# Kernel optimization log

Measured on AMD Instinct MI355X. Metric: run time of the kernel, lower is better.

## Reference

```python
"""Hybrid bidirectional encoder trunk (DEPTH layers), run on two request groups with shared weights.

Each layer: h = RMSNorm(x); one combined input projection of h is partitioned into three parallel
head groups: (A) a multi-scale centred pooling mixer (4 channel groups, windows 2/4/8/16),
(B) bidirectional grouped-query self-attention with per-head RMS-normalised q/k and 2-D axial rotary
positions on a GRID_W-wide token grid, swept in 128-query blocks, and (C) 4-head cross-attention into
256 memory tokens. Every group has its own SiLU gate path from the same projection. Gated group outputs
are concatenated, passed through one output projection, RMS-normalised (sandwich norm) and added to x.

Inputs:  x_prompt (BATCH, SEQ, D_MODEL), x_sample (DEC_BATCH, DEC_SEQ, D_MODEL),
         mem_prompt (BATCH, 256, D_MODEL), mem_sample (DEC_BATCH, 256, D_MODEL), per-layer stacked weights.
Outputs: (y_prompt (BATCH, SEQ, D_MODEL), y_sample (DEC_BATCH, DEC_SEQ, D_MODEL)).
"""
import jax, jax.numpy as jnp
from jax import lax
import numpy as np

D_MODEL = 1024
BATCH = 16
SEQ = 2048
DEPTH = 2
DEC_BATCH = 4
DEC_SEQ = 4096

GRID_W = 64
N_MEM = 256
HEAD_DIM = 64
N_HEADS = 8
N_KV_HEADS = 2
ATTN_W = N_HEADS * HEAD_DIM
KV_W = N_KV_HEADS * HEAD_DIM
POOL_W = 256
POOL_WINDOWS = (2, 4, 8, 16)
POOL_GROUP = POOL_W // len(POOL_WINDOWS)
N_XHEADS = 4
XATTN_W = N_XHEADS * HEAD_DIM
MIX_W = POOL_W + ATTN_W + XATTN_W
IN_W = 2 * POOL_W + 2 * ATTN_W + 2 * KV_W + 2 * XATTN_W
Q_BLOCK = 128
ROPE_THETA = 10000.0
ROPE_PAIRS = HEAD_DIM // 4
EPS = 1e-6


def rms_norm(x, g):
    xf = x.astype(jnp.float32)
    y = xf * lax.rsqrt(jnp.mean(xf * xf, axis=-1, keepdims=True) + EPS)
    return (y * g.astype(jnp.float32)).astype(x.dtype)


def axial_rope(T):
    rows = T // GRID_W
    row = jnp.repeat(jnp.arange(rows), GRID_W).astype(jnp.float32)
    col = jnp.tile(jnp.arange(GRID_W), rows).astype(jnp.float32)
    freqs = ROPE_THETA ** (-jnp.arange(ROPE_PAIRS, dtype=jnp.float32) / ROPE_PAIRS)
    ang = jnp.stack([row[:, None] * freqs, col[:, None] * freqs], axis=1)
    return jnp.cos(ang), jnp.sin(ang)


def apply_rope(x, cos, sin):
    B, T, H, D = x.shape
    xr = x.astype(jnp.float32).reshape(B, T, H, 2, 2, ROPE_PAIRS)
    a, b = xr[..., 0, :], xr[..., 1, :]
    c, s = cos[None, :, None], sin[None, :, None]
    out = jnp.stack([a * c - b * s, b * c + a * s], axis=-2)
    return out.reshape(B, T, H, D).astype(x.dtype)


def multiscale_pool(u, pool_w, pool_scale):
    B, T, _ = u.shape
    uf = u.astype(jnp.float32)
    cs = jnp.concatenate([jnp.zeros((B, 1, POOL_W), jnp.float32), jnp.cumsum(uf, axis=1)], axis=1)
    t = jnp.arange(T)
    outs = []
    for g, w in enumerate(POOL_WINDOWS):
        lo = jnp.clip(t - w // 2, 0, T)
        hi = jnp.clip(t + w - w // 2, 0, T)
        sl = slice(g * POOL_GROUP, (g + 1) * POOL_GROUP)
        csg = cs[:, :, sl]
        cnt = (hi - lo).astype(jnp.float32)[None, :, None]
        mean = (jnp.take(csg, hi, axis=1) - jnp.take(csg, lo, axis=1)) / cnt
        d = (mean - uf[:, :, sl]).astype(u.dtype)
        outs.append(jnp.einsum('btc,cd->btd', d, pool_w[g]))
    return jnp.concatenate(outs, axis=-1) * pool_scale


def block_self_attention(q, k, v):
    B, T, H, D = q.shape
    G = H // N_KV_HEADS
    nb = T // Q_BLOCK
    qb = q.reshape(B, nb, Q_BLOCK, N_KV_HEADS, G, D).transpose(1, 0, 2, 3, 4, 5)
    scale = D ** -0.5

    def one_block(qblk):
        s = jnp.einsum('bqkgd,bskd->bkgqs', qblk, k, preferred_element_type=jnp.float32) * scale
        p = jax.nn.softmax(s, axis=-1)
        return jnp.einsum('bkgqs,bskd->bqkgd', p.astype(v.dtype), v)

    o = lax.map(one_block, qb)
    return o.transpose(1, 0, 2, 3, 4, 5).reshape(B, T, H * D)


def memory_attention(q, k, v):
    B, T, XH, D = q.shape
    s = jnp.einsum('bthd,bmhd->bhtm', q, k, preferred_element_type=jnp.float32) * (D ** -0.5)
    p = jax.nn.softmax(s, axis=-1)
    return jnp.einsum('bhtm,bmhd->bthd', p.astype(v.dtype), v).reshape(B, T, XH * D)


SPLITS = [int(i) for i in np.cumsum([POOL_W, POOL_W, ATTN_W, KV_W, KV_W, ATTN_W, XATTN_W])]


def hybrid_layer(x, mem, cos, sin, norm_pre, norm_post, w_in, pool_w, pool_scale,
                 q_norm, k_norm, mem_norm, w_mem_kv, w_out):
    B, T, _ = x.shape
    h = rms_norm(x, norm_pre)
    z = jnp.einsum('btd,de->bte', h, w_in)
    u_pool, g_pool, q, k, v, g_attn, q_x, g_x = jnp.split(z, SPLITS, axis=-1)

    pool_out = multiscale_pool(u_pool, pool_w, pool_scale) * jax.nn.silu(g_pool)

    q = apply_rope(rms_norm(q.reshape(B, T, N_HEADS, HEAD_DIM), q_norm), cos, sin)
    k = apply_rope(rms_norm(k.reshape(B, T, N_KV_HEADS, HEAD_DIM), k_norm), cos, sin)
    v = v.reshape(B, T, N_KV_HEADS, HEAD_DIM)
    attn_out = block_self_attention(q, k, v) * jax.nn.silu(g_attn)

    mh = rms_norm(mem, mem_norm)
    kv_m = jnp.einsum('bmd,de->bme', mh, w_mem_kv)
    k_m, v_m = jnp.split(kv_m, [XATTN_W], axis=-1)
    M = mem.shape[1]
    x_out = memory_attention(q_x.reshape(B, T, N_XHEADS, HEAD_DIM),
                             k_m.reshape(B, M, N_XHEADS, HEAD_DIM),
                             v_m.reshape(B, M, N_XHEADS, HEAD_DIM)) * jax.nn.silu(g_x)

    mix = jnp.concatenate([pool_out, attn_out, x_out], axis=-1)
    y = jnp.einsum('bte,ed->btd', mix, w_out)
    return x + rms_norm(y, norm_post)


def run_trunk(x, mem, norm_pre, norm_post, w_in, pool_w, pool_scale,
              q_norm, k_norm, mem_norm, w_mem_kv, w_out):
    cos, sin = axial_rope(x.shape[1])
    for l in range(DEPTH):
        x = hybrid_layer(x, mem, cos, sin, norm_pre[l], norm_post[l], w_in[l], pool_w[l], pool_scale[l],
                         q_norm[l], k_norm[l], mem_norm[l], w_mem_kv[l], w_out[l])
    return x


def setup_inputs(seed: int = 0) -> dict:
    key = jax.random.key(seed)
    ks = jax.random.split(key, 16)
    f32 = jnp.float32

    def gain(k, shape):
        return 1.0 + 0.02 * jax.random.normal(k, shape, f32)

    return {
        "x_prompt": jax.random.normal(ks[0], (BATCH, SEQ, D_MODEL), f32),
        "x_sample": jax.random.normal(ks[1], (DEC_BATCH, DEC_SEQ, D_MODEL), f32),
        "mem_prompt": jax.random.normal(ks[2], (BATCH, N_MEM, D_MODEL), f32),
        "mem_sample": jax.random.normal(ks[3], (DEC_BATCH, N_MEM, D_MODEL), f32),
        "norm_pre": gain(ks[4], (DEPTH, D_MODEL)),
        "norm_post": gain(ks[5], (DEPTH, D_MODEL)),
        "w_in": jax.random.normal(ks[6], (DEPTH, D_MODEL, IN_W), f32) * D_MODEL ** -0.5,
        "pool_w": jax.random.normal(ks[7], (DEPTH, len(POOL_WINDOWS), POOL_GROUP, POOL_GROUP), f32) * POOL_GROUP ** -0.5,
        "pool_scale": 1.0 + 0.1 * jax.random.normal(ks[8], (DEPTH, POOL_W), f32),
        "q_norm": gain(ks[9], (DEPTH, HEAD_DIM)),
        "k_norm": gain(ks[10], (DEPTH, HEAD_DIM)),
        "mem_norm": gain(ks[11], (DEPTH, D_MODEL)),
        "w_mem_kv": jax.random.normal(ks[12], (DEPTH, D_MODEL, 2 * XATTN_W), f32) * D_MODEL ** -0.5,
        "w_out": jax.random.normal(ks[13], (DEPTH, MIX_W, D_MODEL), f32) * MIX_W ** -0.5,
    }


def reference(x_prompt, x_sample, mem_prompt, mem_sample, norm_pre, norm_post, w_in, pool_w, pool_scale,
              q_norm, k_norm, mem_norm, w_mem_kv, w_out):
    y_prompt = run_trunk(x_prompt, mem_prompt, norm_pre, norm_post, w_in, pool_w, pool_scale,
                         q_norm, k_norm, mem_norm, w_mem_kv, w_out)
    y_sample = run_trunk(x_sample, mem_sample, norm_pre, norm_post, w_in, pool_w, pool_scale,
                         q_norm, k_norm, mem_norm, w_mem_kv, w_out)
    return (y_prompt, y_sample)
```

## Files before the change

kernel.hip:

```cpp
#include <hip/hip_runtime.h>
#include <hip/hip_cooperative_groups.h>
#include <stdint.h>
#include <cstdio>
namespace cg = cooperative_groups;

typedef unsigned short bf16_t;
typedef short bf16x8 __attribute__((ext_vector_type(8)));
typedef float f32x4 __attribute__((ext_vector_type(4)));
typedef float f32x16 __attribute__((ext_vector_type(16)));
typedef unsigned u32x4 __attribute__((ext_vector_type(4)));
typedef unsigned u32x2 __attribute__((ext_vector_type(2)));
typedef __bf16 bf16x2_t __attribute__((ext_vector_type(2)));
typedef float f32x2_t __attribute__((ext_vector_type(2)));
#define DI __device__ __forceinline__

constexpr int NTOK = 49152;
constexpr int NPROMPT = 32768;
constexpr int DM = 1024;
constexpr int INW = 2304;
constexpr int NMEMTOK = 5120;
constexpr int DEPTH = 2;
constexpr float EPS = 1e-6f;
constexpr float L2E = 1.4426950408889634f;

constexpr size_t OFF_H    = 0;
constexpr size_t OFF_Z    = OFF_H + (size_t)NTOK * DM * 2;
constexpr size_t OFF_VT   = OFF_Z + (size_t)NTOK * INW * 2;
constexpr size_t OFF_MIX  = OFF_VT + (size_t)NTOK * 128 * 2;
constexpr size_t OFF_WIN  = OFF_MIX + (size_t)NTOK * DM * 2;
constexpr size_t OFF_WOUT = OFF_WIN + (size_t)DEPTH * INW * DM * 2;
constexpr size_t OFF_WMEM = OFF_WOUT + (size_t)DEPTH * DM * DM * 2;
constexpr size_t OFF_PW   = OFF_WMEM + (size_t)DEPTH * 512 * DM * 2;
constexpr size_t OFF_MH   = OFF_PW + (size_t)DEPTH * 4 * 64 * 64 * 2;
constexpr size_t OFF_KM   = OFF_MH + (size_t)DEPTH * NMEMTOK * DM * 2;
constexpr size_t OFF_VMT  = OFF_KM + (size_t)DEPTH * NMEMTOK * 256 * 2;
constexpr size_t OFF_ROPE = OFF_VMT + (size_t)DEPTH * NMEMTOK * 256 * 2;
constexpr size_t OFF_BAR  = OFF_ROPE + 64 * 16 * 2 * 4;
constexpr size_t BAR_BYTES = 3456 * 4;
constexpr size_t WS_TOTAL = OFF_BAR + BAR_BYTES;

struct Params {
    const float* x_prompt; const float* x_sample; const float* mem_prompt; const float* mem_sample;
    const float* norm_pre; const float* norm_post; const float* w_in; const float* pool_w; const float* pool_scale;
    const float* q_norm; const float* k_norm; const float* mem_norm; const float* w_mem_kv; const float* w_out;
    float* out; unsigned char* ws;
    int phase_begin; int phase_end;
};

DI unsigned pk_bf16(float a, float b) {
    f32x2_t v = {a, b};
    bf16x2_t r = __builtin_convertvector(v, bf16x2_t);
    return __builtin_bit_cast(unsigned, r);
}
DI int opaque_tid() { int t = threadIdx.x; asm volatile("" : "+v"(t)); return t; }
DI void lds_barrier() { asm volatile("s_waitcnt lgkmcnt(0)\n\ts_barrier" ::: "memory"); }
DI float bflo(unsigned u) { return __uint_as_float(u << 16); }
DI float bfhi(unsigned u) { return __uint_as_float(u & 0xffff0000u); }
template <int CTRL> DI float dppf(float v) { return __uint_as_float(__builtin_amdgcn_update_dpp(0u, __float_as_uint(v), CTRL, 0xf, 0xf, true)); }
DI float x16_add(float v) { auto r = __builtin_amdgcn_permlane16_swap(__float_as_uint(v), __float_as_uint(v), false, false); return __uint_as_float(r[0]) + __uint_as_float(r[1]); }
DI float x32_add(float v) { auto r = __builtin_amdgcn_permlane32_swap(__float_as_uint(v), __float_as_uint(v), false, false); return __uint_as_float(r[0]) + __uint_as_float(r[1]); }
DI float x16_max(float v) { auto r = __builtin_amdgcn_permlane16_swap(__float_as_uint(v), __float_as_uint(v), false, false); return fmaxf(__uint_as_float(r[0]), __uint_as_float(r[1])); }
DI float x32_max(float v) { auto r = __builtin_amdgcn_permlane32_swap(__float_as_uint(v), __float_as_uint(v), false, false); return fmaxf(__uint_as_float(r[0]), __uint_as_float(r[1])); }
DI float wave_sum(float v) {
    v += dppf<0xB1>(v); v += dppf<0x4E>(v); v += dppf<0x141>(v); v += dppf<0x140>(v);
    v = x16_add(v); v = x32_add(v);
    return v;
}
DI float wave_max(float v) {
    v = fmaxf(v, dppf<0xB1>(v)); v = fmaxf(v, dppf<0x4E>(v)); v = fmaxf(v, dppf<0x141>(v)); v = fmaxf(v, dppf<0x140>(v));
    v = x16_max(v); v = x32_max(v);
    return v;
}
DI float xhalf_max(float v) {
    auto r = __builtin_amdgcn_permlane32_swap(__float_as_uint(v), __float_as_uint(v), false, false);
    return fmaxf(__uint_as_float(r[0]), __uint_as_float(r[1]));
}
DI float silu_f(float x) { return x * __builtin_amdgcn_rcpf(1.0f + __builtin_amdgcn_exp2f(-x * L2E)); }
DI f32x4 mfma16(bf16x8 a, bf16x8 b, f32x4 c) { return __builtin_amdgcn_mfma_f32_16x16x32_bf16(a, b, c, 0, 0, 0); }
DI f32x16 mfma32(bf16x8 a, bf16x8 b, f32x16 c) { return __builtin_amdgcn_mfma_f32_32x32x16_bf16(a, b, c, 0, 0, 0); }

DI void transpose_tile(const float* __restrict__ src, int ldn, bf16_t* __restrict__ dst, int ldk, int k0, int n0, unsigned char* smem) {
    float* tile = (float*)smem;
    const int tid = opaque_tid();
    __syncthreads();
#pragma unroll
    for (int i = 0; i < 2; ++i) {
        const int id = tid + 512 * i, r = id >> 4, c4 = id & 15;
        const f32x4 v = *(const f32x4*)(src + (size_t)(k0 + r) * ldn + n0 + c4 * 4);
        tile[r * 65 + c4 * 4 + 0] = v[0]; tile[r * 65 + c4 * 4 + 1] = v[1]; tile[r * 65 + c4 * 4 + 2] = v[2]; tile[r * 65 + c4 * 4 + 3] = v[3];
    }
    __syncthreads();
    {
        const int n = tid >> 3, kc = tid & 7;
        float v[8];
#pragma unroll
        for (int j = 0; j < 8; ++j) v[j] = tile[(kc * 8 + j) * 65 + n];
        u32x4 o; o.x = pk_bf16(v[0], v[1]); o.y = pk_bf16(v[2], v[3]); o.z = pk_bf16(v[4], v[5]); o.w = pk_bf16(v[6], v[7]);
        *(u32x4*)(dst + (size_t)(n0 + n) * ldk + k0 + kc * 8) = o;
    }
}

struct RowIn { f32x4 v[4]; };
DI RowIn rms_row_load(const float* __restrict__ src, int lane) {
    RowIn r;
#pragma unroll
    for (int j = 0; j < 4; ++j) r.v[j] = *(const f32x4*)(src + j * 256 + lane * 4);
    return r;
}
DI void rms_row_finish(const RowIn& in, const float* __restrict__ g, bf16_t* __restrict__ dst, int lane) {
    f32x4 v[4]; float ss = 0.f;
#pragma unroll
    for (int j = 0; j < 4; ++j) { v[j] = in.v[j]; ss += v[j][0] * v[j][0] + v[j][1] * v[j][1] + v[j][2] * v[j][2] + v[j][3] * v[j][3]; }
    ss = wave_sum(ss);
    const float r = rsqrtf(ss * (1.0f / 1024.0f) + EPS);
#pragma unroll
    for (int j = 0; j < 4; ++j) {
        const f32x4 gg = *(const f32x4*)(g + j * 256 + lane * 4);
        u32x2 o; o.x = pk_bf16(v[j][0] * r * gg[0], v[j][1] * r * gg[1]); o.y = pk_bf16(v[j][2] * r * gg[2], v[j][3] * r * gg[3]);
        *(u32x2*)(dst + j * 256 + lane * 4) = o;
    }
}

DI void rope_entry(int idx, float* table) {
    const int n = idx >> 4, pp = idx & 15;
    double fd = 1.0;
    for (int i = 0; i < pp; ++i) fd *= 0.5623413251903491;
    const float f = (float)fd;
    const float a = (float)n * f;
    double r = (double)a;
    const double k = rint(r * 0.15915494309189535);
    r -= k * 6.283185307179586;
    const double r2 = r * r;
    double sn = r, cs = 1.0, ts = r, tc = 1.0;
    for (int i = 1; i <= 16; ++i) {
        tc = -tc * r2 / (double)((2 * i - 1) * (2 * i));
        ts = -ts * r2 / (double)((2 * i) * (2 * i + 1));
        cs += tc; sn += ts;
    }
    table[idx * 2] = (float)cs; table[idx * 2 + 1] = (float)sn;
}

struct EpiArgs {
    bf16_t* C;
    bf16_t* VT;
    const float* qn; const float* kn; const float* rope;
};

DI int g8_lds_byte(int r, int c) { const int st = (r >> 4) * 2 + (c >> 5), rr = r & 15, cc = c & 31, ob = rr * 64 + cc * 2; return st * 1024 + (ob ^ (((ob >> 9) & 1) << 5)); }
DI void g8_stage_rc(int b, int& R, int& C) { const int st = b >> 10, sb = b & 1023, swz = sb ^ (((sb >> 9) & 1) << 5); R = (st >> 1) * 16 + (swz >> 6); C = (st & 1) * 32 + ((swz & 63) >> 1); }

template <int MODE>
DI void gemm_tile(const bf16_t* __restrict__ A, const bf16_t* __restrict__ Bt, int m0, int n0, const EpiArgs& e, unsigned char* smem) {
    constexpr int K = 1024, BK = 64, HALF = 128, HTB = 16384, nt = K / BK;
    const int tid = opaque_tid(), lane = tid & 63, wave = tid >> 6;
    const int wr = wave >> 2, wc = wave & 3, fr = lane & 15, fq = lane >> 4;
    int sR0, sC0, sR1, sC1;
    g8_stage_rc(tid * 16, sR0, sC0); g8_stage_rc(tid * 16 + 8192, sR1, sC1);
    const unsigned so0b = (unsigned)(sR0 * K + sC0) * 2u, so1b = (unsigned)(sR1 * K + sC1) * 2u;
    __attribute__((address_space(3))) unsigned char* lds = (__attribute__((address_space(3))) unsigned char*)smem;
#define G8_SA(b, h) (((b) * 2 + (h)) * HTB)
#define G8_SB(b, h) ((4 + (b) * 2 + (h)) * HTB)
#define G8_STAGE(POFF, BASE, br, kt) { const unsigned char* g_ = (const unsigned char*)((BASE) + (size_t)(br) * K + (kt) * BK); \
        __builtin_amdgcn_global_load_lds((const __attribute__((address_space(1))) unsigned*)(g_ + so0b), (__attribute__((address_space(3))) unsigned*)(lds + (POFF) + tid * 16), 16, 0, 0); \
        __builtin_amdgcn_global_load_lds((const __attribute__((address_space(1))) unsigned*)(g_ + so1b), (__attribute__((address_space(3))) unsigned*)(lds + (POFF) + tid * 16 + 8192), 16, 0, 0); }
    const int lane_off = (fr * 64 + fq * 16) ^ ((fr >> 3) << 5);
    const unsigned ldsA = (unsigned)(size_t)lds + (unsigned)(lane_off + wr * 8192);
    const unsigned ldsB = (unsigned)(size_t)lds + (unsigned)(lane_off + wc * 4096);
#define G8_DSR(dst, addr, OFF) asm volatile("ds_read_b128 %0, %1 offset:" #OFF : "=v"(dst) : "v"(addr))
#define G8_LDA(dst, b, h) { const unsigned a_ = ldsA + G8_SA(b, h); \
        G8_DSR(dst[0][0], a_, 0); G8_DSR(dst[0][1], a_, 1024); G8_DSR(dst[1][0], a_, 2048); G8_DSR(dst[1][1], a_, 3072); \
        G8_DSR(dst[2][0], a_, 4096); G8_DSR(dst[2][1], a_, 5120); G8_DSR(dst[3][0], a_, 6144); G8_DSR(dst[3][1], a_, 7168); }
#define G8_LDB(dst, b, h) { const unsigned a_ = ldsB + G8_SB(b, h); \
        G8_DSR(dst[0][0], a_, 0); G8_DSR(dst[0][1], a_, 1024); G8_DSR(dst[1][0], a_, 2048); G8_DSR(dst[1][1], a_, 3072); }
#define G8_TIE_A(AT) asm volatile("s_waitcnt lgkmcnt(0)" : "+v"(AT[0][0]), "+v"(AT[0][1]), "+v"(AT[1][0]), "+v"(AT[1][1]), "+v"(AT[2][0]), "+v"(AT[2][1]), "+v"(AT[3][0]), "+v"(AT[3][1]) :: "memory")
#define G8_TIE_B(BX) asm volatile("s_waitcnt lgkmcnt(0)" : "+v"(BX[0][0]), "+v"(BX[0][1]), "+v"(BX[1][0]), "+v"(BX[1][1]) :: "memory")
#define G8_MMA(ai, bj, AT, BX) { __builtin_amdgcn_s_setprio(1); \
        _Pragma("unroll") for (int m = 0; m < 4; ++m) _Pragma("unroll") for (int n = 0; n < 2; ++n) _Pragma("unroll") for (int k = 0; k < 2; ++k) \
            acc[ai][bj][m][n] = mfma16(BX[n][k], AT[m][k], acc[ai][bj][m][n]); \
        __builtin_amdgcn_s_setprio(0); }
#define G8_WV(n) asm volatile("s_waitcnt vmcnt(" #n ")" ::: "memory")
#define G8_WL(n) asm volatile("s_waitcnt lgkmcnt(" #n ")" ::: "memory")
#define G8_BAR __builtin_amdgcn_s_barrier()
#define G8_SCHED __builtin_amdgcn_sched_barrier(0)
    f32x4 acc[2][2][4][2];
#pragma unroll
    for (int a = 0; a < 2; ++a)
#pragma unroll
        for (int b = 0; b < 2; ++b)
#pragma unroll
            for (int m = 0; m < 4; ++m)
#pragma unroll
                for (int n = 0; n < 2; ++n) acc[a][b][m][n] = (f32x4){0.f, 0.f, 0.f, 0.f};
    bf16x8 At[4][2], B0[2][2], B1[2][2];
    __syncthreads();
    G8_STAGE(G8_SB(0, 0), Bt, n0, 0); G8_STAGE(G8_SA(0, 0), A, m0, 0);
    G8_STAGE(G8_SB(0, 1), Bt, n0 + HALF, 0); G8_STAGE(G8_SA(0, 1), A, m0 + HALF, 0);
    if (wr == 1) G8_BAR;
    G8_WV(4); G8_BAR;
    G8_STAGE(G8_SB(1, 0), Bt, n0, 1); G8_STAGE(G8_SA(1, 0), A, m0, 1); G8_STAGE(G8_SB(1, 1), Bt, n0 + HALF, 1);
    G8_WV(6); G8_BAR;
    for (int t = 0; t < nt - 2; t += 2) {
        G8_LDB(B0, 0, 0); G8_SCHED; G8_LDA(At, 0, 0); G8_STAGE(G8_SA(1, 1), A, m0 + HALF, t + 1);
        G8_WL(8); G8_BAR; G8_TIE_B(B0); G8_TIE_A(At); G8_MMA(0, 0, At, B0); G8_BAR; G8_SCHED;
        G8_LDB(B1, 0, 1); G8_STAGE(G8_SB(0, 0), Bt, n0, t + 2);
        G8_BAR; G8_TIE_B(B1); G8_MMA(0, 1, At, B1); G8_BAR;
        G8_LDA(At, 0, 1); G8_STAGE(G8_SA(0, 0), A, m0, t + 2);
        G8_BAR; G8_TIE_A(At); G8_MMA(1, 0, At, B0); G8_BAR; G8_SCHED;
        G8_STAGE(G8_SB(0, 1), Bt, n0 + HALF, t + 2);
        G8_WV(6); G8_BAR; G8_MMA(1, 1, At, B1); G8_BAR;
        G8_LDB(B0, 1, 0); G8_SCHED; G8_LDA(At, 1, 0); G8_STAGE(G8_SA(0, 1), A, m0 + HALF, t + 2);
        G8_WL(8); G8_BAR; G8_TIE_B(B0); G8_TIE_A(At); G8_MMA(0, 0, At, B0); G8_BAR; G8_SCHED;
        G8_LDB(B1, 1, 1); G8_STAGE(G8_SB(1, 0), Bt, n0, t + 3);
        G8_BAR; G8_TIE_B(B1); G8_MMA(0, 1, At, B1); G8_BAR;
        G8_LDA(At, 1, 1); G8_STAGE(G8_SA(1, 0), A, m0, t + 3);
        G8_BAR; G8_TIE_A(At); G8_MMA(1, 0, At, B0); G8_BAR; G8_SCHED;
        G8_STAGE(G8_SB(1, 1), Bt, n0 + HALF, t + 3);
        G8_WV(6); G8_BAR; G8_MMA(1, 1, At, B1); G8_BAR;
    }
    {
        G8_LDB(B0, 0, 0); G8_LDA(At, 0, 0); G8_STAGE(G8_SA(1, 1), A, m0 + HALF, nt - 1);
        G8_BAR; G8_TIE_B(B0); G8_TIE_A(At); G8_MMA(0, 0, At, B0); G8_BAR;
        G8_LDB(B1, 0, 1); G8_BAR; G8_TIE_B(B1); G8_MMA(0, 1, At, B1); G8_BAR;
        G8_LDA(At, 0, 1); G8_WV(4); G8_BAR; G8_TIE_A(At); G8_MMA(1, 0, At, B0); G8_MMA(1, 1, At, B1); G8_BAR;
    }
    {
        G8_LDB(B0, 1, 0); G8_LDA(At, 1, 0); G8_WV(2); G8_BAR; G8_TIE_B(B0); G8_TIE_A(At); G8_MMA(0, 0, At, B0); G8_BAR;
        G8_LDB(B1, 1, 1); G8_WV(0); G8_BAR; G8_TIE_B(B1); G8_MMA(0, 1, At, B1); G8_BAR;
        G8_LDA(At, 1, 1); G8_BAR; G8_TIE_A(At); G8_MMA(1, 0, At, B0); G8_MMA(1, 1, At, B1); G8_BAR;
    }
    if (wr == 0) G8_BAR;
#undef G8_SA
#undef G8_SB
#undef G8_STAGE
#undef G8_LDA
#undef G8_LDB
#undef G8_DSR
#undef G8_TIE_A
#undef G8_TIE_B
#undef G8_MMA
#undef G8_WV
#undef G8_WL
#undef G8_BAR
#undef G8_SCHED

    const int tid_e = opaque_tid(), wave_e = tid_e >> 6;
    const int wr_e = wave_e >> 2, wc_e = wave_e & 3, fr_e = tid_e & 15, fq_e = (tid_e >> 4) & 3;
    const int tok_w = m0 + wr_e * 64 + fr_e;
    const int col_w = n0 + wc_e * 32 + 4 * fq_e;
    if (MODE == 1) {
#pragma unroll
        for (int ai = 0; ai < 2; ++ai)
#pragma unroll
            for (int m = 0; m < 4; ++m) {
                bf16_t* rowp = e.C + (size_t)(tok_w + ai * 128 + m * 16) * 1024 + col_w;
#pragma unroll
                for (int bj = 0; bj < 2; ++bj)
#pragma unroll
                    for (int n = 0; n < 2; ++n) {
                        const f32x4 v = acc[ai][bj][m][n];
                        u32x2 o; o.x = pk_bf16(v[0], v[1]); o.y = pk_bf16(v[2], v[3]);
                        *(u32x2*)(rowp + bj * 128 + n * 16) = o;
                    }
            }
    } else if (MODE == 2) {
        if (n0 == 0) {
#pragma unroll
            for (int ai = 0; ai < 2; ++ai)
#pragma unroll
                for (int m = 0; m < 4; ++m) {
                    bf16_t* rowp = e.C + (size_t)(tok_w + ai * 128 + m * 16) * 256 + col_w;
#pragma unroll
                    for (int bj = 0; bj < 2; ++bj)
#pragma unroll
                        for (int n = 0; n < 2; ++n) {
                            const f32x4 v = acc[ai][bj][m][n];
                            u32x2 o; o.x = pk_bf16(v[0], v[1]); o.y = pk_bf16(v[2], v[3]);
                            *(u32x2*)(rowp + bj * 128 + n * 16) = o;
                        }
                }
        } else {
#pragma unroll
            for (int ai = 0; ai < 2; ++ai)
#pragma unroll
                for (int m = 0; m < 4; ++m) {
                    const int mt = tok_w + ai * 128 + m * 16, b = mt >> 8, mm = mt & 255;
#pragma unroll
                    for (int bj = 0; bj < 2; ++bj)
#pragma unroll
                        for (int n = 0; n < 2; ++n) {
                            const int f = (col_w - 256) + bj * 128 + n * 16, hx = f >> 6, d = f & 63;
                            bf16_t* bp = e.VT + ((size_t)(b * 4 + hx) * 64 + d) * 256 + mm;
#pragma unroll
                            for (int j = 0; j < 4; ++j) bp[(size_t)j * 256] = (bf16_t)(pk_bf16(acc[ai][bj][m][n][j], 0.f) & 0xffffu);
                        }
                }
        }
    } else {
        const bool has_qk = (n0 >= 512 && n0 < 1152);
        float* ssx = (float*)smem;
        if (has_qk) {
#pragma unroll
            for (int ai = 0; ai < 2; ++ai)
#pragma unroll
                for (int bj = 0; bj < 2; ++bj)
#pragma unroll
                    for (int m = 0; m < 4; ++m) {
                        float ss = 0.f;
#pragma unroll
                        for (int n = 0; n < 2; ++n)
#pragma unroll
                            for (int j = 0; j < 4; ++j) ss += acc[ai][bj][m][n][j] * acc[ai][bj][m][n][j];
                        ss = x16_add(ss); ss = x32_add(ss);
                        if (fq_e == 0) ssx[((wave_e * 2 + ai) * 2 + bj) * 64 + m * 16 + fr_e] = ss;
                    }
            __syncthreads();
        }
#pragma unroll
        for (int bj = 0; bj < 2; ++bj) {
            const int cb = n0 + bj * 128 + wc_e * 32;
            const int c64 = cb & ~63;
            if (c64 >= 512 && c64 < 1152) {
                const bool isq = c64 < 1024;
                const float* gn = (isq ? e.qn : e.kn) + (wc_e & 1) * 32 + 4 * fq_e;
                const float osc = isq ? 0.125f * L2E : 1.0f;
                const f32x4 g0 = *(const f32x4*)(gn), g1 = *(const f32x4*)(gn + 16);
#pragma unroll
                for (int ai = 0; ai < 2; ++ai)
#pragma unroll
                    for (int m = 0; m < 4; ++m) {
                        const int tok = tok_w + ai * 128 + m * 16;
                        const float ss = ssx[((wave_e * 2 + ai) * 2 + bj) * 64 + m * 16 + fr_e] + ssx[(((wave_e ^ 1) * 2 + ai) * 2 + bj) * 64 + m * 16 + fr_e];
                        const float rinv = rsqrtf(ss * (1.0f / 64.0f) + EPS);
                        const int t = (tok < NPROMPT) ? (tok & 2047) : (tok & 4095);
                        const int ridx = (wc_e & 1) ? (t & 63) : (t >> 6);
                        const f32x4* rt = (const f32x4*)(e.rope + (ridx * 16 + 4 * fq_e) * 2);
                        const f32x4 r01 = rt[0], r23 = rt[1];
                        const float rc[4] = {r01[0], r01[2], r23[0], r23[2]}, rs[4] = {r01[1], r01[3], r23[1], r23[3]};
                        float oa[4], ob[4];
#pragma unroll
                        for (int j = 0; j < 4; ++j) {
                            const float a = acc[ai][bj][m][0][j] * rinv * g0[j], b = acc[ai][bj][m][1][j] * rinv * g1[j];
                            oa[j] = (a * rc[j] - b * rs[j]) * osc; ob[j] = (b * rc[j] + a * rs[j]) * osc;
                        }
                        bf16_t* rowp = e.C + (size_t)tok * INW + cb + 4 * fq_e;
                        u32x2 w0, w1; w0.x = pk_bf16(oa[0], oa[1]); w0.y = pk_bf16(oa[2], oa[3]); w1.x = pk_bf16(ob[0], ob[1]); w1.y = pk_bf16(ob[2], ob[3]);
                        *(u32x2*)(rowp) = w0; *(u32x2*)(rowp + 16) = w1;
                    }
            } else if (c64 >= 1152 && c64 < 1280) {
#pragma unroll
                for (int ai = 0; ai < 2; ++ai)
#pragma unroll
                    for (int m = 0; m < 4; ++m) {
                        const int tok = tok_w + ai * 128 + m * 16;
#pragma unroll
                        for (int n = 0; n < 2; ++n) {
                            const int f = cb + n * 16 + 4 * fq_e - 1152, kvh = f >> 6, d = f & 63;
                            bf16_t* bp; size_t T;
                            if (tok < NPROMPT) { const int b = tok >> 11, t = tok & 2047; T = 2048; bp = e.VT + ((size_t)(b * 2 + kvh) * 64 + d) * 2048 + t; }
                            else { const int b = (tok - NPROMPT) >> 12, t = tok & 4095; T = 4096; bp = e.VT + (size_t)NPROMPT * 128 + ((size_t)(b * 2 + kvh) * 64 + d) * 4096 + t; }
#pragma unroll
                            for (int j = 0; j < 4; ++j) bp[(size_t)j * T] = (bf16_t)(pk_bf16(acc[ai][bj][m][n][j], 0.f) & 0xffffu);
                        }
                    }
            } else {
                const int kind = (c64 < 256) ? 0 : ((c64 >= 1792 && c64 < 2048) ? 2 : 1);
#pragma unroll
                for (int ai = 0; ai < 2; ++ai)
#pragma unroll
                    for (int m = 0; m < 4; ++m) {
                        bf16_t* rowp = e.C + (size_t)(tok_w + ai * 128 + m * 16) * INW + cb + 4 * fq_e;
#pragma unroll
                        for (int n = 0; n < 2; ++n) {
                            float v[4];
#pragma unroll
                            for (int j = 0; j < 4; ++j) { const float x = acc[ai][bj][m][n][j]; v[j] = (kind == 0) ? x : ((kind == 2) ? x * (0.125f * L2E) : silu_f(x)); }
                            u32x2 o; o.x = pk_bf16(v[0], v[1]); o.y = pk_bf16(v[2], v[3]);
                            *(u32x2*)(rowp + n * 16) = o;
                        }
                    }
            }
        }
    }
}

#define SB_() __builtin_amdgcn_sched_barrier(0)
#define KFRAG(KS, KB) (*(const bf16x8*)(kp + (KB) * 4096 + k_off + ((((KS) * 2 + h) ^ kswz) << 4)))
#define VFRAG(KK, DB) (*(const bf16x8*)(vp + (DB) * 4096 + v_off + ((((KK) * 2 + h) ^ vswz) << 4)))
#define EXP4(S, I0) { _Pragma("unroll") for (int i_ = (I0); i_ < (I0) + 4; ++i_) { S[i_] = __builtin_amdgcn_exp2f(S[i_] - mb); rs += S[i_]; } }
#define EXP4F(S, I0) { f32x2_t a_ = {S[(I0)], S[(I0) + 1]}, b_ = {S[(I0) + 2], S[(I0) + 3]}; \
        a_ = a_ - (f32x2_t){mb, mb}; b_ = b_ - (f32x2_t){mb, mb}; \
        S[(I0)] = __builtin_amdgcn_exp2f(a_.x); S[(I0) + 1] = __builtin_amdgcn_exp2f(a_.y); S[(I0) + 2] = __builtin_amdgcn_exp2f(b_.x); S[(I0) + 3] = __builtin_amdgcn_exp2f(b_.y); \
        rs2 += (f32x2_t){S[(I0)], S[(I0) + 1]} + (f32x2_t){S[(I0) + 2], S[(I0) + 3]}; }
#define EXPQ(S, I0) { if (FIXM) EXP4F(S, I0) else EXP4(S, I0) }
#define PACK8(S, I0) ({ u32x4 t_; t_.x = pk_bf16(S[(I0)], S[(I0) + 1]); t_.y = pk_bf16(S[(I0) + 2], S[(I0) + 3]); t_.z = pk_bf16(S[(I0) + 4], S[(I0) + 5]); t_.w = pk_bf16(S[(I0) + 6], S[(I0) + 7]); __builtin_bit_cast(bf16x8, t_); })
DI float max8(const f32x16& s, int i0, float mx) {
    mx = fmaxf(fmaxf(mx, s[i0]), s[i0 + 1]); mx = fmaxf(fmaxf(mx, s[i0 + 2]), s[i0 + 3]);
    mx = fmaxf(fmaxf(mx, s[i0 + 4]), s[i0 + 5]); mx = fmaxf(fmaxf(mx, s[i0 + 6]), s[i0 + 7]);
    return mx;
}
#define EXP2F(S, I0) { S[(I0)] = __builtin_amdgcn_exp2f(S[(I0)]); S[(I0) + 1] = __builtin_amdgcn_exp2f(S[(I0) + 1]); rs += S[(I0)] + S[(I0) + 1]; \
        asm volatile("" : "+v"(S[(I0)]), "+v"(S[(I0) + 1]), "+v"(rs)); }
#define PIN1(X) asm volatile("" : "+v"(X))
template <bool DO_PV, bool DO_QK>
DI void attn_step_fix(f32x16& s0, f32x16& s1, f32x16& n0, f32x16& n1, const bf16x8 (&pp)[4], bf16x8 (&pc)[4],
                      f32x16& o0, f32x16& o1, const float m, float& lsum, const bf16x8 (&qf)[4],
                      const unsigned char* kp, const unsigned char* vp, int k_off, int kswz, int v_off, int vswz, int h) {
    bf16x8 va0, vb0, va1, vb1, va2, vb2, va3, vb3, ka0, kb0, ka1, kb1, ka2, kb2, ka3, kb3;
    float rs = 0.f;
    if (DO_PV) { va0 = VFRAG(0, 0); vb0 = VFRAG(0, 1); va1 = VFRAG(1, 0); vb1 = VFRAG(1, 1); }
    EXP2F(s0, 0);  if (DO_PV) { o0 = mfma32(va0, pp[0], o0); va2 = VFRAG(2, 0); vb2 = VFRAG(2, 1); } SB_();
    EXP2F(s0, 2);  if (DO_PV) { o1 = mfma32(vb0, pp[0], o1); va3 = VFRAG(3, 0); vb3 = VFRAG(3, 1); } SB_();
    EXP2F(s0, 4);  if (DO_PV) { o0 = mfma32(va1, pp[1], o0); } if (DO_QK) { ka0 = KFRAG(0, 0); kb0 = KFRAG(0, 1); } SB_();
    EXP2F(s0, 6);  if (DO_PV) { o1 = mfma32(vb1, pp[1], o1); } if (DO_QK) { ka1 = KFRAG(1, 0); kb1 = KFRAG(1, 1); } SB_();
    EXP2F(s0, 8);  if (DO_PV) { o0 = mfma32(va2, pp[2], o0); } SB_();
    EXP2F(s0, 10); if (DO_PV) { o1 = mfma32(vb2, pp[2], o1); } pc[0] = PACK8(s0, 0); PIN1(pc[0]); SB_();
    EXP2F(s0, 12); if (DO_PV) { o0 = mfma32(va3, pp[3], o0); } SB_();
    EXP2F(s0, 14); if (DO_PV) { o1 = mfma32(vb3, pp[3], o1); } SB_();
    EXP2F(s1, 0);  if (DO_QK) { n0 = mfma32(ka0, qf[0], (f32x16){0.f, 0.f, 0.f, 0.f, 0.f, 0.f, 0.f, 0.f, 0.f, 0.f, 0.f, 0.f, 0.f, 0.f, 0.f, 0.f}); ka2 = KFRAG(2, 0); kb2 = KFRAG(2, 1); } pc[1] = PACK8(s0, 8); PIN1(pc[1]); SB_();
    EXP2F(s1, 2);  if (DO_QK) { n1 = mfma32(kb0, qf[0], (f32x16){0.f, 0.f, 0.f, 0.f, 0.f, 0.f, 0.f, 0.f, 0.f, 0.f, 0.f, 0.f, 0.f, 0.f, 0.f, 0.f}); ka3 = KFRAG(3, 0); kb3 = KFRAG(3, 1); } SB_();
    EXP2F(s1, 4);  if (DO_QK) { n0 = mfma32(ka1, qf[1], n0); } SB_();
    EXP2F(s1, 6);  if (DO_QK) { n1 = mfma32(kb1, qf[1], n1); } SB_();
    EXP2F(s1, 8);  if (DO_QK) { n0 = mfma32(ka2, qf[2], n0); } pc[2] = PACK8(s1, 0); PIN1(pc[2]); SB_();
    EXP2F(s1, 10); if (DO_QK) { n1 = mfma32(kb2, qf[2], n1); } SB_();
    EXP2F(s1, 12); if (DO_QK) { n0 = mfma32(ka3, qf[3], n0); } SB_();
    EXP2F(s1, 14); if (DO_QK) { n1 = mfma32(kb3, qf[3], n1); } pc[3] = PACK8(s1, 8); PIN1(pc[3]);
    lsum += rs;
    SB_();
}
template <bool DO_PV, bool DO_QK, bool FIXM>
DI void attn_step(f32x16& s0, f32x16& s1, f32x16& n0, f32x16& n1, const bf16x8 (&pp)[4], bf16x8 (&pc)[4],
                  f32x16& o0, f32x16& o1, float& m, float& lsum, const bf16x8 (&qf)[4],
                  const unsigned char* kp, const unsigned char* vp, int k_off, int kswz, int v_off, int vswz, int h) {
    if (FIXM) { attn_step_fix<DO_PV, DO_QK>(s0, s1, n0, n1, pp, pc, o0, o1, m, lsum, qf, kp, vp, k_off, kswz, v_off, vswz, h); return; }
    bf16x8 va0, vb0, va1, vb1, va2, vb2, va3, vb3, ka0, kb0, ka1, kb1, ka2, kb2, ka3, kb3;
    if (DO_PV) { va0 = VFRAG(0, 0); vb0 = VFRAG(0, 1); va1 = VFRAG(1, 0); vb1 = VFRAG(1, 1); }
    float mx = s0[0];
    if (DO_PV) o0 = mfma32(va0, pp[0], o0);
    if (!FIXM) mx = max8(s0, 0, mx);
    SB_();
    if (DO_PV) { o1 = mfma32(vb0, pp[0], o1); va2 = VFRAG(2, 0); vb2 = VFRAG(2, 1); }
    if (!FIXM) mx = max8(s0, 8, mx);
    SB_();
    if (DO_PV) { o0 = mfma32(va1, pp[1], o0); va3 = VFRAG(3, 0); vb3 = VFRAG(3, 1); }
    if (!FIXM) mx = max8(s1, 0, mx);
    SB_();
    if (DO_PV) o1 = mfma32(vb1, pp[1], o1);
    bool need = false; float alpha = 1.0f;
    if (!FIXM) {
        mx = max8(s1, 8, mx);
        mx = xhalf_max(mx);
        need = mx > m + 8.0f;
        const float mnew = need ? mx : m;
// ... 346 lines not shown
            xn[8 * j + 4 + i] = xv[2 * j + 1][i] + y[8 * j + 4 + i] * r * g1[i];
        }
    }
#pragma unroll
    for (int i = 0; i < 16; ++i) ss2 += xn[i] * xn[i];
#pragma unroll
    for (int j = 0; j < 2; ++j) {
        *(f32x4*)(xdst + j * 512 + lane * 8) = (f32x4){xn[8 * j], xn[8 * j + 1], xn[8 * j + 2], xn[8 * j + 3]};
        *(f32x4*)(xdst + j * 512 + lane * 8 + 4) = (f32x4){xn[8 * j + 4], xn[8 * j + 5], xn[8 * j + 6], xn[8 * j + 7]};
    }
    if (!last) {
        ss2 = wave_sum(ss2);
        const float r2 = rsqrtf(ss2 * (1.0f / 1024.0f) + EPS);
#pragma unroll
        for (int j = 0; j < 2; ++j) {
            const f32x4 g0 = *(const f32x4*)(gpre_next + j * 512 + lane * 8), g1 = *(const f32x4*)(gpre_next + j * 512 + lane * 8 + 4);
            u32x4 o;
            o.x = pk_bf16(xn[8 * j] * r2 * g0[0], xn[8 * j + 1] * r2 * g0[1]);
            o.y = pk_bf16(xn[8 * j + 2] * r2 * g0[2], xn[8 * j + 3] * r2 * g0[3]);
            o.z = pk_bf16(xn[8 * j + 4] * r2 * g1[0], xn[8 * j + 5] * r2 * g1[1]);
            o.w = pk_bf16(xn[8 * j + 6] * r2 * g1[2], xn[8 * j + 7] * r2 * g1[3]);
            *(u32x4*)(yh + j * 512 + lane * 8) = o;
        }
    }
}

#define XB_TMO      128
#define XB_XCNT(j)  (256  + 64 * (j))
#define XB_XSUB(j)  (1280 + 64 * (j))
#define XB_XGEN(j)  (2304 + 64 * (j))
#define XB_TOP      3328
#define XB_TOPGEN   3392
#define XCD_BAR_WORDS 3456
#define XB_SPIN_CAP (1u << 18)
#define LAS __attribute__((address_space(3)))
DI unsigned xb_ld(unsigned* p)              { return __hip_atomic_load(p, __ATOMIC_RELAXED, __HIP_MEMORY_SCOPE_AGENT); }
DI unsigned xb_add(unsigned* p, unsigned v) { return __hip_atomic_fetch_add(p, v, __ATOMIC_RELAXED, __HIP_MEMORY_SCOPE_AGENT); }
DI unsigned xb_xcc_id() { return (unsigned)__builtin_amdgcn_s_getreg((3 << 11) | 20) & 0xFu; }
#define XB_SPIN(cond, bar) do { unsigned _sp = 0; while (cond) { __builtin_amdgcn_s_sleep(1); \
    if ((++_sp & 255u) == 0u) { if (xb_ld(&(bar)[XB_TMO])) break; if (_sp > XB_SPIN_CAP) { atomicAdd(&(bar)[XB_TMO], 1u); break; } } } } while (0)
struct XcdBarrier { unsigned* bar; unsigned x; volatile LAS unsigned* st; };
DI XcdBarrier xcd_barrier_post(unsigned* bar, volatile LAS unsigned* st) {
    XcdBarrier b; b.bar = bar; b.x = xb_xcc_id(); b.st = st;
    if (threadIdx.x == 0) (void)xb_add(&bar[XB_XCNT(b.x)], 1u);
    return b;
}
DI void xcd_barrier_complete(unsigned* bar, unsigned x, unsigned& nloc, unsigned& nx) {
    const unsigned G = gridDim.x * gridDim.y * gridDim.z;
    unsigned sum, cnt, mine, sp = 0u;
    for (;;) {
        sum = 0u; cnt = 0u; mine = 0u;
#pragma unroll
        for (unsigned j = 0; j < 16; ++j) { const unsigned c = xb_ld(&bar[XB_XCNT(j)]); sum += c; cnt += (c > 0u) ? 1u : 0u; mine = (j == x) ? c : mine; }
        if (sum == G) break;
        __builtin_amdgcn_s_sleep(1);
        if ((++sp & 255u) == 0u) { if (xb_ld(&bar[XB_TMO])) break; if (sp > XB_SPIN_CAP) { atomicAdd(&bar[XB_TMO], 1u); break; } }
    }
    nloc = mine > 0u ? mine : 1u; nx = cnt > 0u ? cnt : 1u;
}
DI void xcd_barrier(const XcdBarrier& b) {
    asm volatile("s_waitcnt vmcnt(0)" ::: "memory");
    __syncthreads();
    if (threadIdx.x == 0) {
        unsigned* bar = b.bar;
        __builtin_amdgcn_s_waitcnt(0);
        unsigned nloc = b.st[0], nx = b.st[1];
        if (nloc == 0u) { xcd_barrier_complete(bar, b.x, nloc, nx); b.st[0] = nloc; b.st[1] = nx; }
        const unsigned old = xb_add(&bar[XB_XSUB(b.x)], 1u);
        const unsigned gen = old / nloc;
        if (old + 1u == (gen + 1u) * nloc) {
            __builtin_amdgcn_fence(__ATOMIC_RELEASE, "agent");
            asm volatile("s_waitcnt vmcnt(0)" ::: "memory");
            const unsigned og = xb_add(&bar[XB_TOP], 1u);
            const unsigned tg = og / nx;
            if (og + 1u == (tg + 1u) * nx) xb_add(&bar[XB_TOPGEN], 1u);
            else XB_SPIN(xb_ld(&bar[XB_TOPGEN]) == tg, bar);
            __builtin_amdgcn_fence(__ATOMIC_ACQUIRE, "agent");
            xb_add(&bar[XB_XGEN(b.x)], 1u);
            asm volatile("s_waitcnt vmcnt(0)" ::: "memory");
        } else {
            XB_SPIN(xb_ld(&bar[XB_XGEN(b.x)]) == gen, bar);
            __builtin_amdgcn_fence(__ATOMIC_ACQUIRE, "agent");
            asm volatile("s_waitcnt vmcnt(0)" ::: "memory");
        }
    }
    __syncthreads();
}

__global__ void __launch_bounds__(512, 2) fwd_megakernel(Params p) {
    __shared__ __attribute__((aligned(16))) unsigned char smem[131072];
    __shared__ uint4 xb_words;
    cg::grid_group grid = cg::this_grid();
    const int nb = gridDim.x, bid = blockIdx.x;
    if (threadIdx.x == 0) xb_words = make_uint4(0u, 0u, 0u, 0u);
    __syncthreads();
    XcdBarrier xb = xcd_barrier_post((unsigned*)(p.ws + OFF_BAR), (volatile LAS unsigned*)&xb_words);
    if (p.phase_end > 1000) grid.sync();
    for (int ph = p.phase_begin; ph < p.phase_end; ++ph) {
        unsigned char* ws = p.ws;
        bf16_t* H = (bf16_t*)(ws + OFF_H);
        bf16_t* Z = (bf16_t*)(ws + OFF_Z);
        bf16_t* VT = (bf16_t*)(ws + OFF_VT);
        bf16_t* MIX = (bf16_t*)(ws + OFF_MIX);
        bf16_t* WIN = (bf16_t*)(ws + OFF_WIN);
        bf16_t* WOUT = (bf16_t*)(ws + OFF_WOUT);
        bf16_t* WMEM = (bf16_t*)(ws + OFF_WMEM);
        bf16_t* PW = (bf16_t*)(ws + OFF_PW);
        bf16_t* MH = (bf16_t*)(ws + OFF_MH);
        bf16_t* KM = (bf16_t*)(ws + OFF_KM);
        bf16_t* VMT = (bf16_t*)(ws + OFF_VMT);
        float* ROPE = (float*)(ws + OFF_ROPE);
        if (ph == 0) {
            for (int i = bid; i < 1928; i += nb) {
                if (i < 1152) { const int l = i / 576, j = i % 576, kt = j / 36, ntile = j % 36;
                    transpose_tile(p.w_in + (size_t)l * DM * INW, INW, WIN + (size_t)l * INW * DM, DM, kt * 64, ntile * 64, smem);
                } else if (i < 1664) { const int ii = i - 1152, l = ii / 256, j = ii % 256, kt = j / 16, ntile = j % 16;
                    transpose_tile(p.w_out + (size_t)l * DM * DM, DM, WOUT + (size_t)l * DM * DM, DM, kt * 64, ntile * 64, smem);
                } else if (i < 1920) { const int ii = i - 1664, l = ii / 128, j = ii % 128, kt = j / 8, ntile = j % 8;
                    transpose_tile(p.w_mem_kv + (size_t)l * DM * 512, 512, WMEM + (size_t)l * 512 * DM, DM, kt * 64, ntile * 64, smem);
                } else { const int ii = i - 1920;
                    transpose_tile(p.pool_w + (size_t)ii * 4096, 64, PW + (size_t)ii * 4096, 64, 0, 0, smem);
                }
            }
            {
                const int tid = opaque_tid(), lane = tid & 63, wave = tid >> 6;
                constexpr int NR = NTOK + 2 * NMEMTOK;
                auto desc = [&](int i, const float*& src, const float*& g, bf16_t*& dst) {
                    if (i < NTOK) { src = (i < NPROMPT) ? p.x_prompt + (size_t)i * DM : p.x_sample + (size_t)(i - NPROMPT) * DM; g = p.norm_pre; dst = H + (size_t)i * DM; }
                    else { const int ii = i - NTOK, l = ii / NMEMTOK, mt = ii % NMEMTOK;
                           src = (mt < 4096) ? p.mem_prompt + (size_t)mt * DM : p.mem_sample + (size_t)(mt - 4096) * DM; g = p.mem_norm + l * DM; dst = MH + ((size_t)l * NMEMTOK + mt) * DM; }
                };
                int i = bid * 8 + wave;
                if (i < NR) {
                    const float *s, *g; bf16_t* d; desc(i, s, g, d);
                    RowIn cur = rms_row_load(s, lane);
                    for (; i < NR; i += nb * 8) {
                        const int in = (i + nb * 8 < NR) ? i + nb * 8 : NR - 1;
                        const float *s2, *g2; bf16_t* d2; desc(in, s2, g2, d2);
                        const RowIn nxt = rms_row_load(s2, lane);
                        rms_row_finish(cur, g, d, lane);
                        cur = nxt; g = g2; d = d2;
                    }
                }
            }
            { const int tid = opaque_tid(); for (int i = bid * 512 + tid; i < 1024; i += nb * 512) rope_entry(i, ROPE); }
        } else {
            const int l = (ph - 1) >> 2, sub = (ph - 1) & 3;
            if (sub == 0) {
                EpiArgs e; e.C = Z; e.VT = VT; e.qn = p.q_norm + l * 64; e.kn = p.k_norm + l * 64; e.rope = ROPE;
                const bf16_t* Wl = WIN + (size_t)l * INW * DM;
                EpiArgs e2; e2.C = KM + (size_t)l * NMEMTOK * 256; e2.VT = VMT + (size_t)l * NMEMTOK * 256; e2.qn = nullptr; e2.kn = nullptr; e2.rope = nullptr;
                const bf16_t* Wm = WMEM + (size_t)l * 512 * DM;
                const bf16_t* Am = MH + (size_t)l * NMEMTOK * DM;
                for (int i = bid; i < 1728 + 40; i += nb) {
                    if (i < 1728) {
                        const int j = i >> 3, mg = j / 72, rem = j % 72;
                        const int mt = (i & 7) * 24 + mg * 8 + (rem & 7), ntile = rem >> 3;
                        gemm_tile<0>(H, Wl, mt * 256, ntile * 256, e, smem);
                    } else {
                        const int j = i - 1728;
                        gemm_tile<2>(Am, Wm, (j >> 1) * 256, (j & 1) * 256, e2, smem);
                    }
                }
            } else if (sub == 1) {
                const int lane = opaque_tid() & 63;
                float gq = fabsf(p.q_norm[l * 64 + lane]), gk = fabsf(p.k_norm[l * 64 + lane]);
                gq = wave_max(gq); gk = wave_max(gk);
                const float mfix = 8.0f * gq * gk * 1.02f * L2E;
                const bool fixm = mfix < 28.0f;
                for (int i = bid; i < 3072; i += nb) {
                    if (i < 1536) {
                        int b, kvh, j, T; size_t tok0, vtb;
                        if (i < 512) { const int R = i >> 8, ip = i & 255, grp = ip & 7; j = R * 32 + (ip >> 3); b = grp >> 1; kvh = grp & 1; T = 4096;
                            tok0 = (size_t)NPROMPT + (size_t)b * 4096; vtb = (size_t)NPROMPT * 128 + ((size_t)(b * 2 + kvh) * 64) * 4096; }
                        else { const int ii = i - 512, R = ii >> 8, ip = ii & 255, grp = R * 8 + (ip & 7); j = ip >> 3; b = grp >> 1; kvh = grp & 1; T = 2048;
                            tok0 = (size_t)b * 2048; vtb = ((size_t)(b * 2 + kvh) * 64) * 2048; }
                        const int qblk = j >> 2, head = kvh * 4 + (j & 3);
                        const size_t q0 = tok0 + (size_t)qblk * 256;
                        if (fixm) attn_item<true>(Z + q0 * INW + 512 + head * 64, INW, Z + tok0 * INW + 1024 + kvh * 64, INW, VT + vtb, T, T,
                                  MIX + q0 * 1024 + 256 + head * 64, Z + q0 * INW + 1280 + head * 64, smem, mfix);
                        else attn_item<false>(Z + q0 * INW + 512 + head * 64, INW, Z + tok0 * INW + 1024 + kvh * 64, INW, VT + vtb, T, T,
                                  MIX + q0 * 1024 + 256 + head * 64, Z + q0 * INW + 1280 + head * 64, smem, 0.f);
                    } else if (i < 2304) {
                        const int ii = i - 1536, qb = ii >> 2, hx = ii & 3;
                        const size_t q0 = (size_t)qb * 256;
                        const int b = (q0 < NPROMPT) ? (int)(q0 >> 11) : 16 + (int)((q0 - NPROMPT) >> 12);
cross_item(Z + q0 * INW + 1792 + hx * 64, KM + ((size_t)l * NMEMTOK + (size_t)b * 256) * 256 + hx * 64,
                                   VMT + (size_t)l * NMEMTOK * 256 + ((size_t)(b * 4 + hx) * 64) * 256,
                                   MIX + q0 * 1024 + 768 + hx * 64, Z + q0 * INW + 2048 + hx * 64, smem);
                    } else {
                        pool_item(Z, PW + (size_t)l * 4 * 4096, p.pool_scale + l * 256, MIX, (i - 2304) * 64, smem);
                    }
                }
            } else if (sub == 2) {
                EpiArgs e; e.C = H; e.VT = nullptr; e.qn = nullptr; e.kn = nullptr; e.rope = nullptr;
                const bf16_t* Wl = WOUT + (size_t)l * DM * DM;
                for (int i = bid; i < 768; i += nb) {
                    const int j = i >> 3, mg = j >> 5, rem = j & 31;
                    const int mt = (i & 7) * 24 + mg * 8 + (rem & 7), ntile = rem >> 3;
                    gemm_tile<1>(MIX, Wl, mt * 256, ntile * 256, e, smem);
                }
            } else {
                const bool last = (l == DEPTH - 1);
                auto xsrc = [&](int i) -> const float* {
                    return (l == 0) ? ((i < NPROMPT) ? p.x_prompt + (size_t)i * DM : p.x_sample + (size_t)(i - NPROMPT) * DM) : p.out + (size_t)i * DM; };
                const int tid = opaque_tid(), lane = tid & 63, wave = tid >> 6;
                int i = bid * 8 + wave;
                if (i < NTOK) {
                    PostIn cur = post_row_load(xsrc(i), H + (size_t)i * DM, lane);
                    for (; i < NTOK; i += nb * 8) {
                        const int in = (i + nb * 8 < NTOK) ? i + nb * 8 : i;
                        const PostIn nxt = post_row_load(xsrc(in), H + (size_t)in * DM, lane);
                        post_row_finish(cur, H + (size_t)i * DM, p.norm_post + l * DM, p.norm_pre + (last ? l : l + 1) * DM, p.out + (size_t)i * DM, last, lane);
                        cur = nxt;
                    }
                }
            }
        }
        if (ph + 1 < p.phase_end) xcd_barrier(xb);
    }
}

extern "C" void kernel_launch(void* const* d_in, const int* in_sizes, int n_in, void* d_out, int out_size, void* d_ws, size_t ws_size,
                              hipStream_t stream) {
    static int grid_blocks = 0;
    if (!grid_blocks) {
        int dev = 0, cus = 0, per_cu = 0;
        hipGetDevice(&dev);
        hipDeviceGetAttribute(&cus, hipDeviceAttributeMultiprocessorCount, dev);
        hipOccupancyMaxActiveBlocksPerMultiprocessor(&per_cu, fwd_megakernel, 512, 0);
        if (per_cu > 1) per_cu = 1;
        if (per_cu < 1) per_cu = 1;
        grid_blocks = cus * per_cu;
    }
    Params p{};
    p.x_prompt = (const float*)d_in[0]; p.x_sample = (const float*)d_in[1]; p.mem_prompt = (const float*)d_in[2]; p.mem_sample = (const float*)d_in[3];
    p.norm_pre = (const float*)d_in[4]; p.norm_post = (const float*)d_in[5]; p.w_in = (const float*)d_in[6]; p.pool_w = (const float*)d_in[7];
    p.pool_scale = (const float*)d_in[8]; p.q_norm = (const float*)d_in[9]; p.k_norm = (const float*)d_in[10]; p.mem_norm = (const float*)d_in[11];
    p.w_mem_kv = (const float*)d_in[12]; p.w_out = (const float*)d_in[13];
    p.out = (float*)d_out; p.ws = (unsigned char*)d_ws;
    p.phase_begin = 0; p.phase_end = 1 + 4 * DEPTH;
    if (ws_size < WS_TOTAL) { fprintf(stderr, "workspace too small: %zu < %zu\n", ws_size, (size_t)WS_TOTAL); return; }
    hipMemsetAsync((unsigned char*)d_ws + OFF_BAR, 0, BAR_BYTES, stream);
    void* args[] = {&p};
    hipError_t e = hipLaunchCooperativeKernel((void*)fwd_megakernel, dim3(grid_blocks), dim3(512), args, 0, stream);
    if (e != hipSuccess) fprintf(stderr, "cooperative launch failed: %s (grid %d)\n", hipGetErrorString(e), grid_blocks);
}
```

Measured before the change: 1.731 ms.

## Prefetch next GEMM tile's first K-stages into LDS during current tile's epilogue

In the persistent GEMM loops, each tile now issues the global-to-LDS loads for the next tile's first two K-stages right after its main loop, before running its own epilogue. The next tile then skips its prologue and only waits for those loads. The epilogue's scratch area moves to an LDS region the prefetch does not write. Base pointers and wave indices are made wave-uniform with readfirstlane so address arithmetic runs on scalar registers. The aim is to hide tile-startup latency behind epilogue work, at the risk of LDS hazards if the epilogue scratch overlaps buffers still in flight.

```diff
diff --git a/kernel.hip b/kernel.hip
--- a/kernel.hip
+++ b/kernel.hip
@@ -149,10 +149,17 @@
 DI int g8_lds_byte(int r, int c) { const int st = (r >> 4) * 2 + (c >> 5), rr = r & 15, cc = c & 31, ob = rr * 64 + cc * 2; return st * 1024 + (ob ^ (((ob >> 9) & 1) << 5)); }
 DI void g8_stage_rc(int b, int& R, int& C) { const int st = b >> 10, sb = b & 1023, swz = sb ^ (((sb >> 9) & 1) << 5); R = (st >> 1) * 16 + (swz >> 6); C = (st & 1) * 32 + ((swz & 63) >> 1); }
 
+DI const unsigned char* uniform_ptr(const void* p) {
+    const unsigned long long v = (unsigned long long)p;
+    const unsigned lo = __builtin_amdgcn_readfirstlane((unsigned)v), hi = __builtin_amdgcn_readfirstlane((unsigned)(v >> 32));
+    return (const unsigned char*)(((unsigned long long)hi << 32) | lo);
+}
+
 template <int MODE>
-DI void gemm_tile(const bf16_t* __restrict__ A, const bf16_t* __restrict__ Bt, int m0, int n0, const EpiArgs& e, unsigned char* smem) {
+DI void gemm_tile(const bf16_t* __restrict__ A, const bf16_t* __restrict__ Bt, int m0, int n0, const EpiArgs& e, unsigned char* smem,
+                  bool prefetched, const bf16_t* __restrict__ nA, const bf16_t* __restrict__ nB, int nm0, int nn0) {
     constexpr int K = 1024, BK = 64, HALF = 128, HTB = 16384, nt = K / BK;
-    const int tid = opaque_tid(), lane = tid & 63, wave = tid >> 6;
+    const int tid = opaque_tid(), lane = tid & 63, wave = __builtin_amdgcn_readfirstlane(tid >> 6);
     const int wr = wave >> 2, wc = wave & 3, fr = lane & 15, fq = lane >> 4;
     int sR0, sC0, sR1, sC1;
     g8_stage_rc(tid * 16, sR0, sC0); g8_stage_rc(tid * 16 + 8192, sR1, sC1);
@@ -160,7 +167,7 @@
     __attribute__((address_space(3))) unsigned char* lds = (__attribute__((address_space(3))) unsigned char*)smem;
 #define G8_SA(b, h) (((b) * 2 + (h)) * HTB)
 #define G8_SB(b, h) ((4 + (b) * 2 + (h)) * HTB)
-#define G8_STAGE(POFF, BASE, br, kt) { const unsigned char* g_ = (const unsigned char*)((BASE) + (size_t)(br) * K + (kt) * BK); \
+#define G8_STAGE(POFF, BASE, br, kt) { const unsigned char* g_ = uniform_ptr((BASE) + (size_t)(br) * K + (kt) * BK); \
         __builtin_amdgcn_global_load_lds((const __attribute__((address_space(1))) unsigned*)(g_ + so0b), (__attribute__((address_space(3))) unsigned*)(lds + (POFF) + tid * 16), 16, 0, 0); \
         __builtin_amdgcn_global_load_lds((const __attribute__((address_space(1))) unsigned*)(g_ + so1b), (__attribute__((address_space(3))) unsigned*)(lds + (POFF) + tid * 16 + 8192), 16, 0, 0); }
     const int lane_off = (fr * 64 + fq * 16) ^ ((fr >> 3) << 5);
@@ -192,13 +199,20 @@
 #pragma unroll
                 for (int n = 0; n < 2; ++n) acc[a][b][m][n] = (f32x4){0.f, 0.f, 0.f, 0.f};
     bf16x8 At[4][2], B0[2][2], B1[2][2];
-    __syncthreads();
-    G8_STAGE(G8_SB(0, 0), Bt, n0, 0); G8_STAGE(G8_SA(0, 0), A, m0, 0);
-    G8_STAGE(G8_SB(0, 1), Bt, n0 + HALF, 0); G8_STAGE(G8_SA(0, 1), A, m0 + HALF, 0);
-    if (wr == 1) G8_BAR;
-    G8_WV(4); G8_BAR;
-    G8_STAGE(G8_SB(1, 0), Bt, n0, 1); G8_STAGE(G8_SA(1, 0), A, m0, 1); G8_STAGE(G8_SB(1, 1), Bt, n0 + HALF, 1);
-    G8_WV(6); G8_BAR;
+    if (!prefetched) {
+        __syncthreads();
+        G8_STAGE(G8_SB(0, 0), Bt, n0, 0); G8_STAGE(G8_SA(0, 0), A, m0, 0);
+        G8_STAGE(G8_SB(0, 1), Bt, n0 + HALF, 0); G8_STAGE(G8_SA(0, 1), A, m0 + HALF, 0);
+        if (wr == 1) G8_BAR;
+        G8_WV(4); G8_BAR;
+        G8_STAGE(G8_SB(1, 0), Bt, n0, 1); G8_STAGE(G8_SA(1, 0), A, m0, 1); G8_STAGE(G8_SB(1, 1), Bt, n0 + HALF, 1);
+        G8_WV(6); G8_BAR;
+    } else {
+        G8_WV(0);
+        if (wr == 1) G8_BAR;
+        G8_BAR;
+        G8_BAR;
+    }
     for (int t = 0; t < nt - 2; t += 2) {
         G8_LDB(B0, 0, 0); G8_SCHED; G8_LDA(At, 0, 0); G8_STAGE(G8_SA(1, 1), A, m0 + HALF, t + 1);
         G8_WL(8); G8_BAR; G8_TIE_B(B0); G8_TIE_A(At); G8_MMA(0, 0, At, B0); G8_BAR; G8_SCHED;
@@ -229,6 +243,12 @@
         G8_LDA(At, 1, 1); G8_BAR; G8_TIE_A(At); G8_MMA(1, 0, At, B0); G8_MMA(1, 1, At, B1); G8_BAR;
     }
     if (wr == 0) G8_BAR;
+    if (nA != nullptr) {
+        G8_STAGE(G8_SB(0, 0), nB, nn0, 0); G8_STAGE(G8_SA(0, 0), nA, nm0, 0);
+        G8_STAGE(G8_SB(0, 1), nB, nn0 + HALF, 0); G8_STAGE(G8_SA(0, 1), nA, nm0 + HALF, 0);
+        G8_STAGE(G8_SB(1, 0), nB, nn0, 1); G8_STAGE(G8_SA(1, 0), nA, nm0, 1); G8_STAGE(G8_SB(1, 1), nB, nn0 + HALF, 1);
+    }
+    __builtin_amdgcn_sched_barrier(0);
 #undef G8_SA
 #undef G8_SB
 #undef G8_STAGE
@@ -243,7 +263,7 @@
 #undef G8_BAR
 #undef G8_SCHED
 
-    const int tid_e = opaque_tid(), wave_e = tid_e >> 6;
+    const int tid_e = opaque_tid(), wave_e = __builtin_amdgcn_readfirstlane(tid_e >> 6);
     const int wr_e = wave_e >> 2, wc_e = wave_e & 3, fr_e = tid_e & 15, fq_e = (tid_e >> 4) & 3;
     const int tok_w = m0 + wr_e * 64 + fr_e;
     const int col_w = n0 + wc_e * 32 + 4 * fq_e;
@@ -297,7 +317,7 @@
         }
     } else {
         const bool has_qk = (n0 >= 512 && n0 < 1152);
-        float* ssx = (float*)smem;
+        float* ssx = (float*)(smem + 3 * 16384);
         if (has_qk) {
 #pragma unroll
             for (int ai = 0; ai < 2; ++ai)
@@ -950,15 +970,20 @@
                 EpiArgs e2; e2.C = KM + (size_t)l * NMEMTOK * 256; e2.VT = VMT + (size_t)l * NMEMTOK * 256; e2.qn = nullptr; e2.kn = nullptr; e2.rope = nullptr;
                 const bf16_t* Wm = WMEM + (size_t)l * 512 * DM;
                 const bf16_t* Am = MH + (size_t)l * NMEMTOK * DM;
-                for (int i = bid; i < 1728 + 40; i += nb) {
+                auto tile1 = [&](int i, const bf16_t*& ta, const bf16_t*& tb, int& tm0, int& tn0) {
                     if (i < 1728) {
                         const int j = i >> 3, mg = j / 72, rem = j % 72;
-                        const int mt = (i & 7) * 24 + mg * 8 + (rem & 7), ntile = rem >> 3;
-                        gemm_tile<0>(H, Wl, mt * 256, ntile * 256, e, smem);
-                    } else {
-                        const int j = i - 1728;
-                        gemm_tile<2>(Am, Wm, (j >> 1) * 256, (j & 1) * 256, e2, smem);
-                    }
+                        tm0 = ((i & 7) * 24 + mg * 8 + (rem & 7)) * 256; tn0 = (rem >> 3) * 256; ta = H; tb = Wl;
+                    } else { const int j = i - 1728; tm0 = (j >> 1) * 256; tn0 = (j & 1) * 256; ta = Am; tb = Wm; }
+                };
+                bool pre = false;
+                for (int i = bid; i < 1728 + 40; i += nb) {
+                    const bf16_t *ta, *tb, *na = nullptr, *nbp = nullptr; int tm0, tn0, xm = 0, xn = 0;
+                    tile1(i, ta, tb, tm0, tn0);
+                    if (i + nb < 1728 + 40) tile1(i + nb, na, nbp, xm, xn);
+                    if (i < 1728) gemm_tile<0>(ta, tb, tm0, tn0, e, smem, pre, na, nbp, xm, xn);
+                    else gemm_tile<2>(ta, tb, tm0, tn0, e2, smem, pre, na, nbp, xm, xn);
+                    pre = (na != nullptr);
                 }
             } else if (sub == 1) {
                 const int lane = opaque_tid() & 63;
@@ -993,10 +1018,17 @@
             } else if (sub == 2) {
                 EpiArgs e; e.C = H; e.VT = nullptr; e.qn = nullptr; e.kn = nullptr; e.rope = nullptr;
                 const bf16_t* Wl = WOUT + (size_t)l * DM * DM;
+                auto tile2 = [&](int i, int& tm0, int& tn0) {
+                    const int j = i >> 3, mg = j >> 5, rem = j & 31;
+                    tm0 = ((i & 7) * 24 + mg * 8 + (rem & 7)) * 256; tn0 = (rem >> 3) * 256;
+                };
+                bool pre = false;
                 for (int i = bid; i < 768; i += nb) {
-                    const int j = i >> 3, mg = j >> 5, rem = j & 31;
-                    const int mt = (i & 7) * 24 + mg * 8 + (rem & 7), ntile = rem >> 3;
-                    gemm_tile<1>(MIX, Wl, mt * 256, ntile * 256, e, smem);
+                    int tm0, tn0, xm = 0, xn = 0; tile2(i, tm0, tn0);
+                    const bool more = (i + nb < 768);
+                    if (more) tile2(i + nb, xm, xn);
+                    gemm_tile<1>(MIX, Wl, tm0, tn0, e, smem, pre, more ? MIX : nullptr, Wl, xm, xn);
+                    pre = more;
                 }
             } else {
                 const bool last = (l == DEPTH - 1);
```

Result: no change. 1.725 ms (-0.4%).
